# Performance work log

Hardware: AMD Instinct MI355X
Metric: run time of the kernel (lower is better)

The kernel has to match this reference:

```python
import jax, jax.numpy as jnp
from jax import lax

D_MODEL = 2048
BATCH = 4
SEQ = 8192
DEPTH = 1

GRID_W = 64
CTX_LEN = 256
NH_A = 8
DK_A = 128
DV_A = 256
QK_A = NH_A * DK_A
V_A = NH_A * DV_A
CONV_W = 3
CHUNK = 64
M_INIT = -1e30
NH_B = 16
NKV_B = 4
HD_B = 128
Q_B = NH_B * HD_B
KV_B = NKV_B * HD_B
ROT_HALF = HD_B // 2
ROPE_THETA = 10000.0
Q_BLOCK = 128
EPS = 1e-6
ALPHA = (2 * DEPTH) ** 0.25
BETA = (8 * DEPTH) ** -0.25
KV_WIDTHS = (2 * QK_A, V_A, 4 * NH_A, KV_B, KV_B)
N_KV = 2 * QK_A + V_A + 4 * NH_A + 2 * KV_B
OUT_WIDTHS = (V_A, V_A, Q_B, Q_B, 2 * D_MODEL)
N_IN = N_KV + 2 * V_A + 2 * Q_B + 2 * D_MODEL


def _split(p, widths, start=0):
    outs = []
    off = start
    for w in widths:
        outs.append(p[..., off:off + w])
        off += w
    return outs


def layer_norm(x, w=None, b=None):
    xf = x.astype(jnp.float32)
    mu = xf.mean(-1, keepdims=True)
    var = jnp.mean(jnp.square(xf - mu), -1, keepdims=True)
    y = (xf - mu) * lax.rsqrt(var + EPS)
    if w is not None:
        y = y * w.astype(jnp.float32) + b.astype(jnp.float32)
    return y.astype(x.dtype)


def rms_norm(x, w):
    xf = x.astype(jnp.float32)
    y = xf * lax.rsqrt(jnp.mean(jnp.square(xf), -1, keepdims=True) + EPS)
    return (y * w.astype(jnp.float32)).astype(x.dtype)


def dwconv_centred(x, w, b):
    T = x.shape[1]
    pad = CONV_W // 2
    xp = jnp.pad(x, ((0, 0), (pad, CONV_W - 1 - pad), (0, 0)))
    y = b
    for j in range(CONV_W):
        y = y + xp[:, j:j + T] * w[j]
    return y


def rope_tables(n):
    rows_n = n // GRID_W
    row = jnp.repeat(jnp.arange(rows_n), GRID_W).astype(jnp.float32)
    col = jnp.tile(jnp.arange(GRID_W), rows_n).astype(jnp.float32)
    inv = ROPE_THETA ** (-jnp.arange(0, ROT_HALF, 2, dtype=jnp.float32) / ROT_HALF)
    ang_r = row[:, None] * inv[None]
    ang_c = col[:, None] * inv[None]
    return (jnp.cos(ang_r), jnp.sin(ang_r), jnp.cos(ang_c), jnp.sin(ang_c))


def _rot(xh, cos, sin):
    h = xh.shape[-1] // 2
    x1, x2 = xh[..., :h], xh[..., h:]
    cos = cos[None, :, None, :]
    sin = sin[None, :, None, :]
    return jnp.concatenate([x1 * cos - x2 * sin, x1 * sin + x2 * cos], axis=-1)


def apply_rope_2d(x, rope):
    cr, sr, cc, sc = rope
    xf = x.astype(jnp.float32)
    y = jnp.concatenate([_rot(xf[..., :ROT_HALF], cr, sr),
                         _rot(xf[..., ROT_HALF:], cc, sc)], axis=-1)
    return y.astype(x.dtype)


def zero_state(b):
    return (jnp.zeros((b, NH_A, DV_A, DK_A), jnp.float32),
            jnp.zeros((b, NH_A, DK_A), jnp.float32),
            jnp.full((b, NH_A), M_INIT, jnp.float32))


def mlstm_chunked(q, k, v, log_i, log_f, state):
    B, T, H, _ = q.shape
    nc = T // CHUNK

    def to_chunks(a):
        a = a.reshape((B, nc, CHUNK, H) + a.shape[3:])
        return jnp.moveaxis(a, (1, 3), (0, 2))

    tril = jnp.tril(jnp.ones((CHUNK, CHUNK), bool))

    def step(carry, xs):
        C0, n0, m0 = carry
        qc, kc, vc, ic, fc = xs
        b = jnp.cumsum(fc, axis=-1)
        d = jnp.where(tril, b[..., :, None] - b[..., None, :] + ic[..., None, :], -jnp.inf)
        m_inter = b + m0[..., None]
        m = jnp.maximum(m_inter, d.max(-1))
        w = jnp.exp(d - m[..., None])
        a = jnp.exp(m_inter - m)
        s = jnp.einsum('bhjd,bhsd->bhjs', qc, kc) * w
        num = (a[..., None] * jnp.einsum('bhvd,bhjd->bhjv', C0, qc)
               + jnp.einsum('bhjs,bhsv->bhjv', s, vc))
        den = a * jnp.einsum('bhd,bhjd->bhj', n0, qc) + s.sum(-1)
        h = num / jnp.maximum(jnp.abs(den), jnp.exp(-m))[..., None]
        m_end = m[..., -1]
        w_end = jnp.exp(b[..., -1:] - b + ic - m_end[..., None])
        a_end = a[..., -1]
        C = a_end[..., None, None] * C0 + jnp.einsum('bhs,bhsv,bhsd->bhvd', w_end, vc, kc)
        n = a_end[..., None] * n0 + jnp.einsum('bhs,bhsd->bhd', w_end, kc)
        return (C, n, m_end), h

    xs = tuple(to_chunks(a) for a in (q, k, v, log_i, log_f))
    state, h = lax.scan(step, state, xs)
    h = jnp.moveaxis(h, (0, 2), (1, 3)).reshape(B, T, H, v.shape[-1])
    return h, state


def mlstm_final_state(k, v, log_i, log_f):
    b = jnp.cumsum(log_f, axis=1)
    g = b[:, -1:] - b + log_i
    m = g.max(axis=1)
    w = jnp.exp(g - m[:, None])
    C = jnp.einsum('bth,bthv,bthd->bhvd', w, v, k)
    n = jnp.einsum('bth,bthd->bhd', w, k)
    return (C, n, m)


def _flip(*arrs):
    return [jnp.flip(a, axis=1) for a in arrs]


def mlstm_inputs(qk_pre, v_a, if_a, conv_w, conv_b, b_if):
    B, T = v_a.shape[:2]
    qk = jax.nn.silu(dwconv_centred(qk_pre, conv_w, conv_b)).astype(jnp.float32)
    q = qk[..., :QK_A].reshape(B, T, NH_A, DK_A)
    k = qk[..., QK_A:].reshape(B, T, NH_A, DK_A) * (DK_A ** -0.5)
    v = v_a.astype(jnp.float32).reshape(B, T, NH_A, DV_A)
    gt = (if_a + b_if).astype(jnp.float32).reshape(B, T, 4, NH_A)
    fwd = (gt[:, :, 0], jax.nn.log_sigmoid(gt[:, :, 1]))
    bwd = (gt[:, :, 2], jax.nn.log_sigmoid(gt[:, :, 3]))
    return q, k, v, fwd, bwd


def attn_kv(k_b, v_b, k_norm_w, rope):
    B, T = k_b.shape[:2]
    k = rms_norm(k_b.reshape(B, T, NKV_B, HD_B), k_norm_w)
    if rope is not None:
        k = apply_rope_2d(k, rope)
    return k, v_b.reshape(B, T, NKV_B, HD_B)


def attend_blocks(q, k_all, v_all):
    B, S = q.shape[:2]
    G = NH_B // NKV_B
    nb = S // Q_BLOCK
    qb = q.reshape(B, nb, Q_BLOCK, NKV_B, G, HD_B).transpose(1, 0, 2, 3, 4, 5)
    scale = HD_B ** -0.5

    def one(qblk):
        s = jnp.einsum('bqkgd,btkd->bkgqt', qblk, k_all).astype(jnp.float32) * scale
        p = jax.nn.softmax(s, axis=-1).astype(v_all.dtype)
        return jnp.einsum('bkgqt,btkd->bqkgd', p, v_all)

    o = lax.map(one, qb)
    return o.transpose(1, 0, 2, 3, 4, 5).reshape(B, S, Q_B)


def branch_merge(h_a, o_attn, o_a, z_a, z_b, g_logits, mh_norm_w, w_ba, w_bb, w_out):
    B, T = h_a.shape[:2]
    h = rms_norm(h_a, mh_norm_w.reshape(NH_A, DV_A)).reshape(B, T, V_A)
    y_a = (jax.nn.sigmoid(o_a) * h * jax.nn.silu(z_a)) @ w_ba
    y_b = (o_attn * jax.nn.silu(z_b)) @ w_bb
    g_a, g_b = jnp.split(g_logits, 2, axis=-1)
    return (jax.nn.sigmoid(g_a) * y_a + jax.nn.sigmoid(g_b) * y_b) @ w_out


def trunk_layer(x, ctx, c, c_ctx, rope, w_mod, b_mod, w_in, b_if, conv_w, conv_b,
                mh_norm_w, q_norm_w, k_norm_w, w_ba, w_bb, w_out, ln_w, ln_b, update_ctx):
    B, S = x.shape[:2]
    T_c = ctx.shape[1]
    shift, scale, gate = [m[:, None, :] for m in jnp.split(jax.nn.silu(c) @ w_mod + b_mod, 3, axis=-1)]
    shift_c, scale_c, gate_c = jnp.split(jax.nn.silu(c_ctx) @ w_mod + b_mod, 3, axis=-1)
    u = layer_norm(x) * (1 + scale) + shift
    u_c = layer_norm(ctx) * (1 + scale_c) + shift_c
    p = u @ w_in
    p_c = u_c @ (w_in if update_ctx else w_in[:, :N_KV])

    qk_c, va_c, if_c, kb_c, vb_c = _split(p_c, KV_WIDTHS)
    qc, kc, vc, gf_c, gb_c = mlstm_inputs(qk_c, va_c, if_c, conv_w, conv_b, b_if)
    k_bc, v_bc = attn_kv(kb_c, vb_c, k_norm_w, None)
    if update_ctx:
        h_cf, st_f = mlstm_chunked(qc, kc, vc, *gf_c, zero_state(B))
        h_cb, st_b = mlstm_chunked(*_flip(qc, kc, vc, *gb_c), zero_state(B))
        h_c = (h_cf + jnp.flip(h_cb, axis=1)).astype(ctx.dtype)
        o_ac, z_ac, q_bc, z_bc, g_c = _split(p_c, OUT_WIDTHS, N_KV)
        q_bc = rms_norm(q_bc.reshape(B, T_c, NH_B, HD_B), q_norm_w)
        o_attn_c = attend_blocks(q_bc, k_bc, v_bc)
        out_c = branch_merge(h_c, o_attn_c, o_ac, z_ac, z_bc, g_c, mh_norm_w, w_ba, w_bb, w_out)
        ctx_new = layer_norm(ALPHA * ctx + gate_c * out_c, ln_w, ln_b)
    else:
        st_f = mlstm_final_state(kc, vc, *gf_c)
        st_b = mlstm_final_state(*_flip(kc, vc, *gb_c))
        ctx_new = ctx

    qk_l, va_l, if_l, kb_l, vb_l = _split(p, KV_WIDTHS)
    o_a, z_a, q_b, z_b, g_l = _split(p, OUT_WIDTHS, N_KV)
    ql, kl, vl, gf_l, gb_l = mlstm_inputs(qk_l, va_l, if_l, conv_w, conv_b, b_if)
    h_f, _ = mlstm_chunked(ql, kl, vl, *gf_l, st_f)
    h_b, _ = mlstm_chunked(*_flip(ql, kl, vl, *gb_l), st_b)
    h_l = (h_f + jnp.flip(h_b, axis=1)).astype(x.dtype)

    q_l = apply_rope_2d(rms_norm(q_b.reshape(B, S, NH_B, HD_B), q_norm_w), rope)
    k_bl, v_bl = attn_kv(kb_l, vb_l, k_norm_w, rope)
    k_all = jnp.concatenate([k_bc, k_bl], axis=1)
    v_all = jnp.concatenate([v_bc, v_bl], axis=1)
    o_attn = attend_blocks(q_l, k_all, v_all)

    out = branch_merge(h_l, o_attn, o_a, z_a, z_b, g_l, mh_norm_w, w_ba, w_bb, w_out)
    x_new = layer_norm(ALPHA * x + gate * out, ln_w, ln_b)
    return x_new, ctx_new


def setup_inputs(seed: int = 0) -> dict:
    key = jax.random.key(seed)
    ks = jax.random.split(key, 20)
    D = D_MODEL
    nrm = jax.random.normal
    b_if_i = 0.1 * nrm(ks[8], (DEPTH, 2, 1, NH_A))
    b_if_f = 3.0 + 0.5 * nrm(ks[9], (DEPTH, 2, 1, NH_A))
    b_if = jnp.concatenate([b_if_i, b_if_f], axis=2).reshape(DEPTH, 4 * NH_A)
    return {
# ... rest of the reference not shown
```

## Files before the change

### kernel.hip

```cpp
#include <hip/hip_runtime.h>
#include <hip/hip_cooperative_groups.h>
#include <cstdio>
#include <cstdint>
namespace cg = cooperative_groups;

constexpr int DM = 2048, NB = 4, SEQ = 8192, CTXL = 256;
constexpr int M_TOK = NB * SEQ, M_CTX = NB * CTXL, M_ALL = M_TOK + M_CTX;
constexpr int SKV = CTXL + SEQ;
constexpr int N_IN = 17440, N1P = 17664;
constexpr float LN_EPS = 1e-6f;
constexpr float ALPHA_DN = 1.189207115002721f;
constexpr int LDS_BYTES = 132 * 1024;

constexpr size_t SZ_W2 = (size_t)2048 * 2048 * 2;
constexpr size_t SZ_ALL = (size_t)M_ALL * 2048 * 2;
constexpr size_t SZ_TOK = (size_t)M_TOK * 2048 * 2;
constexpr size_t SZ_KV = (size_t)NB * SKV * 512 * 2;
constexpr size_t OFF_WT_BA = 0, OFF_WT_BB = SZ_W2, OFF_WT_OUT = 2 * SZ_W2;
constexpr size_t OFF_MOD = 3 * SZ_W2;
constexpr size_t OFF_ROPE = OFF_MOD + 131072;
constexpr size_t OFF_U = OFF_ROPE + 32768;
constexpr size_t OFF_QAKA = OFF_U;
constexpr size_t OFF_QKPRE = OFF_U + SZ_ALL;
constexpr size_t OFF_HF = OFF_QKPRE, OFF_MERGED = OFF_QKPRE;
// ... 190 lines not shown
          u32x4 w; w.x = cvt_pk_bf16(r[0], r[1]); w.y = cvt_pk_bf16(r[2], r[3]); w.z = cvt_pk_bf16(r[4], r[5]); w.w = cvt_pk_bf16(r[6], r[7]);
          *(u32x4*)(O + row * 2048) = w; }
      return;
    }
    bf16_t* O; int ld = 2048, act = 0; size_t rowbase = (size_t)pm * 256;
    if (pn < 8) { O = (bf16_t*)(ws + OFF_QKPRE) + pn * 256; }
    else if (pn < 16) { O = (bf16_t*)(ws + OFF_VA) + (pn - 8) * 256; }
    else if (pn < 18) { O = (bf16_t*)(ws + OFF_KBRAW) + (pn - 16) * 256; ld = 512; }
    else if (pn < 20) { O = (bf16_t*)(ws + OFF_VALL) + (pn - 18) * 256; ld = 512;
      rowbase = lat ? (size_t)(pm >> 5) * SKV + CTXL + (size_t)(pm & 31) * 256 : (size_t)(pm - 128) * SKV; }
    else { if (!lat) return;
      if (pn < 45) { O = (bf16_t*)(ws + OFF_QB) + (pn - 37) * 256; }
      else if (pn < 53) { O = (bf16_t*)(ws + OFF_ZB) + (pn - 45) * 256; act = 1; }
      else if (pn < 61) { O = (bf16_t*)dout + (pn - 53) * 256; act = 2; }
      else { O = (bf16_t*)dout + (size_t)M_TOK * 2048 + (pn - 61) * 256; act = 2; } }
#pragma unroll
    for (int ai = 0; ai < 2; ++ai)
#pragma unroll
      for (int m = 0; m < 4; ++m) { bf16_t* rowp = O + (rowbase + ai * 128 + rl + m * 16) * ld + cl;
#pragma unroll
        for (int bj = 0; bj < 2; ++bj) { f32x4 v0 = acc[ai][bj][m][0], v1 = acc[ai][bj][m][1];
          if (act == 1) {
#pragma unroll
            for (int e = 0; e < 4; ++e) { v0[e] = siluf_(v0[e]); v1[e] = siluf_(v1[e]); } }
          else if (act == 2) {
#pragma unroll
            for (int e = 0; e < 4; ++e) { v0[e] = sigmoidf_(v0[e]); v1[e] = sigmoidf_(v1[e]); } }
          u32x4 w; w.x = cvt_pk_bf16(v0[0], v0[1]); w.y = cvt_pk_bf16(v0[2], v0[3]); w.z = cvt_pk_bf16(v1[0], v1[1]); w.w = cvt_pk_bf16(v1[2], v1[3]);
          *(u32x4*)(rowp + bj * 128) = w; } }
  }
};
struct Epi2a {
  static constexpr bool PERM = true, AFTER_DRAIN = false;
  float* tmp; const bf16_t* sg;
  __device__ __forceinline__ void operator()(const f32x4 (&acc)[2][2][4][2], const pg8::Unit& u, int wr, int wc, int fr, int fq) const {
    const int col0 = u.pn * 256 + wc * 32 + 8 * fq;
#pragma unroll
    for (int ai = 0; ai < 2; ++ai)
#pragma unroll
      for (int m = 0; m < 4; ++m) { const size_t off = (size_t)(u.pm * 256 + ai * 128 + wr * 64 + fr + m * 16) * 2048 + col0;
#pragma unroll
        for (int bj = 0; bj < 2; ++bj) { const u32x4 s = *(const u32x4*)(sg + off + bj * 128);
          f32x4 a = acc[ai][bj][m][0], b = acc[ai][bj][m][1];
          a[0] *= bflo(s.x); a[1] *= bfhi(s.x); a[2] *= bflo(s.y); a[3] *= bfhi(s.y);
          b[0] *= bflo(s.z); b[1] *= bfhi(s.z); b[2] *= bflo(s.w); b[3] *= bfhi(s.w);
          *(f32x4*)(tmp + off + bj * 128) = a; *(f32x4*)(tmp + off + bj * 128 + 4) = b; } }
  }
};
struct Epi2b {
  static constexpr bool PERM = true, AFTER_DRAIN = false;
  const float* tmp; const bf16_t* sg; bf16_t* merged;
  __device__ __forceinline__ void operator()(const f32x4 (&acc)[2][2][4][2], const pg8::Unit& u, int wr, int wc, int fr, int fq) const {
    const int col0 = u.pn * 256 + wc * 32 + 8 * fq;
#pragma unroll
    for (int ai = 0; ai < 2; ++ai)
#pragma unroll
      for (int m = 0; m < 4; ++m) { const size_t off = (size_t)(u.pm * 256 + ai * 128 + wr * 64 + fr + m * 16) * 2048 + col0;
#pragma unroll
        for (int bj = 0; bj < 2; ++bj) { const u32x4 s = *(const u32x4*)(sg + off + bj * 128);
          const f32x4 t0 = *(const f32x4*)(tmp + off + bj * 128), t1 = *(const f32x4*)(tmp + off + bj * 128 + 4);
          f32x4 a = acc[ai][bj][m][0], b = acc[ai][bj][m][1];
          a[0] = t0[0] + a[0] * bflo(s.x); a[1] = t0[1] + a[1] * bfhi(s.x); a[2] = t0[2] + a[2] * bflo(s.y); a[3] = t0[3] + a[3] * bfhi(s.y);
          b[0] = t1[0] + b[0] * bflo(s.z); b[1] = t1[1] + b[1] * bfhi(s.z); b[2] = t1[2] + b[2] * bflo(s.w); b[3] = t1[3] + b[3] * bfhi(s.w);
          u32x4 w; w.x = cvt_pk_bf16(a[0], a[1]); w.y = cvt_pk_bf16(a[2], a[3]); w.z = cvt_pk_bf16(b[0], b[1]); w.w = cvt_pk_bf16(b[2], b[3]);
          *(u32x4*)(merged + off + bj * 128) = w; } }
  }
};
struct Epi3 {
  static constexpr bool PERM = false, AFTER_DRAIN = false;
  const float* x; const float* mod; float* y;
  __device__ __forceinline__ void operator()(const f32x4 (&acc)[2][2][4][2], const pg8::Unit& u, int wr, int wc, int fr, int fq) const {
    const int col0 = u.pn * 256 + wc * 32 + 4 * fq;
    const float* gate = mod + (size_t)(u.pm >> 5) * 6144 + 4096 + col0;
    f32x4 gv[2][2];
#pragma unroll
    for (int bj = 0; bj < 2; ++bj)
#pragma unroll
      for (int n = 0; n < 2; ++n) gv[bj][n] = *(const f32x4*)(gate + bj * 128 + n * 16);
#pragma unroll
    for (int ai = 0; ai < 2; ++ai)
#pragma unroll
      for (int m = 0; m < 4; ++m) { const size_t off = (size_t)(u.pm * 256 + ai * 128 + wr * 64 + fr + m * 16) * 2048 + col0;
#pragma unroll
        for (int bj = 0; bj < 2; ++bj)
#pragma unroll
          for (int n = 0; n < 2; ++n) { const f32x4 xv = *(const f32x4*)(x + off + bj * 128 + n * 16);
            *(f32x4*)(y + off + bj * 128 + n * 16) = xv * ALPHA_DN + gv[bj][n] * acc[ai][bj][m][n]; } }
  }
};

__device__ __forceinline__ int orig_col(int n) {
  if (n < 4096) return n;
  if (n < 4608) return 4128 + (n - 4096);
  if (n < 5120) return 4640 + (n - 4608);
  if (n < 5152) return 4096 + (n - 5120);
  if (n < 5376) return -1;
  if (n < 9472) { const int t = n - 5376, j = t >> 8, r = t & 255; return r < 128 ? 5152 + 128 * j + r : 7200 + 128 * j + (r - 128); }
  if (n < 11520) return 9248 + (n - 9472);
  if (n < 13568) return 11296 + (n - 11520);
  return 13344 + (n - 13568);
}
__device__ void phase0_prep(const Params& p, unsigned char* lds) {
  int tid_l = threadIdx.x; asm volatile("" : "+v"(tid_l)); const int tid = tid_l, wid = tid >> 6, lane = tid & 63;
  unsigned char* ws = p.ws;
  for (int idx = blockIdx.x * 512 + tid; idx < 4096; idx += gridDim.x * 512) {
    const int pos = idx >> 5, i = idx & 31; const float inv = powf(10000.0f, -(float)(2 * i) / 64.0f); const float ang = (float)pos * inv;
    float2 cs; cs.x = cosf(ang); cs.y = sinf(ang); ((float2*)(ws + OFF_ROPE))[idx] = cs; }
  float* sl = (float*)lds; float* red = sl + 5 * 2048; bool did = false;
  for (int it = blockIdx.x; it < 192; it += gridDim.x) {
    if (!did) { for (int i = tid; i < 5 * 2048; i += 512) { const int r = i >> 11, k = i & 2047; const float c = (r < 4) ? p.in[1][r * 2048 + k] : p.in[3][k]; sl[i] = c / (1.0f + expf(-c)); }
      __syncthreads(); did = true; }
    const int col = lane & 31, kh = lane >> 5, n = it * 32 + col;
    float a0 = 0.f, a1 = 0.f, a2 = 0.f, a3 = 0.f, a4 = 0.f;
    const float* wp = p.in[4] + (size_t)(wid * 256 + kh) * 6144 + n;
#pragma unroll 8
    for (int i = 0; i < 128; ++i) { const int k = wid * 256 + 2 * i + kh; const float w = wp[(size_t)(2 * i) * 6144];
      a0 += sl[k] * w; a1 += sl[2048 + k] * w; a2 += sl[4096 + k] * w; a3 += sl[6144 + k] * w; a4 += sl[8192 + k] * w; }
    a0 += __shfl_xor(a0, 32); a1 += __shfl_xor(a1, 32); a2 += __shfl_xor(a2, 32); a3 += __shfl_xor(a3, 32); a4 += __shfl_xor(a4, 32);
    if (kh == 0) { red[(wid * 5 + 0) * 32 + col] = a0; red[(wid * 5 + 1) * 32 + col] = a1; red[(wid * 5 + 2) * 32 + col] = a2; red[(wid * 5 + 3) * 32 + col] = a3; red[(wid * 5 + 4) * 32 + col] = a4; }
    __syncthreads();
    if (tid < 160) { const int r = tid >> 5, c = tid & 31; float s = 0.f;
// ... 254 lines not shown
  bf16_t* qo = Qb + (long)(wid * QBLK + 4 * hi) * LDQ + r32; const bf16_t* zo = qo + (long)((OFF_ZB - OFF_QB) / 2);
#pragma unroll
  for (int r = 0; r < 16; ++r) { const int ro = ((r & 3) + 8 * (r >> 2)) * LDQ;
    const float z0 = bf2f(zo[ro]), z1 = bf2f(zo[ro + 32]), z2 = bf2f(zo[ro + 64]), z3 = bf2f(zo[ro + 96]);
    const float v0 = o[0][r] * rli[r] * z0, v1 = o[1][r] * rli[r] * z1, v2 = o[2][r] * rli[r] * z2, v3 = o[3][r] * rli[r] * z3;
    qo[ro] = (bf16_t)(cvtpk(v0, v0) & 0xffffu); qo[ro + 32] = (bf16_t)(cvtpk(v1, v1) & 0xffffu); qo[ro + 64] = (bf16_t)(cvtpk(v2, v2) & 0xffffu); qo[ro + 96] = (bf16_t)(cvtpk(v3, v3) & 0xffffu);
    asm volatile("" ::: "memory"); }
#undef SLOAD
#undef SWRITE
#undef SWAIT
#undef RESC
}
}

namespace ml {
using att::crow; using att::cvtpk; using att::v_st; using att::v_rd_base; using att::v_rd_off; using att::tr_read;
constexpr int O_QS = 0, O_KS = 17408, O_C0 = 34816, O_KTR = 52224, O_VTR = 68608, O_SP = 84992, O_F = 94208;
constexpr int NCH = 132;
template <int KS> __device__ __forceinline__ bf16x8 trfrag(int vb) {
  const s16x4 l = tr_read<v_rd_off(0, KS, 0)>(vb), h = tr_read<v_rd_off(0, KS, 1)>(vb);
  asm volatile("s_waitcnt lgkmcnt(0)" ::: "memory"); SBAR();
  return PKLH(l, h);
}
__device__ __forceinline__ bf16x8 scale_frag(bf16x8 v, const float* we) {
  const u32x4 w = *reinterpret_cast<const u32x4*>(&v); float f[8]; unpack8(w, f);
  const float4 s0 = *(const float4*)we, s1 = *(const float4*)(we + 4);
  f[0] *= s0.x; f[1] *= s0.y; f[2] *= s0.z; f[3] *= s0.w; f[4] *= s1.x; f[5] *= s1.y; f[6] *= s1.z; f[7] *= s1.w;
  const u32x4 o = pack8(f); return *reinterpret_cast<const bf16x8*>(&o);
}
__device__ __forceinline__ int chunk_row0(int c, int b, bool rev) {
  if (!rev) return c < 4 ? M_TOK + b * CTXL + 64 * c : b * SEQ + 64 * (c - 4);
  return c < 4 ? M_TOK + b * CTXL + 64 * (3 - c) : b * SEQ + 64 * (131 - c);
}
__device__ void mlstm_scan(const Params& p, char* lds, int item) {
  int tid_l = threadIdx.x; asm volatile("" : "+v"(tid_l)); const int tid = tid_l, wid = __builtin_amdgcn_readfirstlane(tid >> 6), lane = tid & 63, r32 = lane & 31, hi = lane >> 5;
  const int dir = item & 1, vs = (item >> 1) & 3, bh = item >> 3, b = bh >> 3, h = bh & 7;
  const bool rev = dir != 0;
  const bf16_t* QK = (const bf16_t*)(p.ws + OFF_QAKA); const bf16_t* VA = (const bf16_t*)(p.ws + OFF_VA); const float* GT = (const float*)(p.ws + OFF_GATES);
  bf16_t* H = (bf16_t*)(p.ws + (rev ? OFF_HB : OFF_HF));
  float* F = (float*)(lds + O_F); float *G = F, *MX = F + 64, *A = F + 128, *EM = F + 192, *WE = F + 256, *NQ = F + 320, *RS = F + 384, *N0 = F + 512, *SC = F + 640;
  for (int i = tid; i < 64 * 272 / 4; i += 512) ((unsigned*)(lds + O_C0))[i] = 0u;
  if (tid < 128) N0[tid] = 0.f;
  f32x16 cacc = {}; f32x16 acc1 = {}; float nreg = 0.f, m0 = -1e30f;
  const float bi = p.in[7][dir * 16 + h], bfb = p.in[7][dir * 16 + 8 + h];
  const int qrow0 = tid >> 4, qc = (tid & 15) * 8, vrow = tid >> 3, vc = (tid & 7) * 8;
  const int jnat = 63 - lane; const bool flip = !rev;
  bf16x8 q0, q1, k0, k1, v0; float gi = 0.f, gf = 0.f;
  { const int R0 = chunk_row0(0, b, rev); const bf16_t* qp = QK + (size_t)(R0 + qrow0) * 2048 + h * 128 + qc;
    q0 = *(const bf16x8*)qp; q1 = *(const bf16x8*)(qp + 32 * 2048); k0 = *(const bf16x8*)(qp + 1024); k1 = *(const bf16x8*)(qp + 1024 + 32 * 2048);
    v0 = *(const bf16x8*)(VA + (size_t)(R0 + vrow) * 2048 + h * 256 + vs * 64 + vc);
    if (wid == 0) { gi = GT[(size_t)(R0 + (flip ? lane : jnat)) * 32 + dir * 16 + h]; gf = GT[(size_t)(R0 + (flip ? lane : jnat)) * 32 + dir * 16 + 8 + h]; } }
  const int w4 = wid & 3, t_hi = w4 >> 1, t_lo = w4 & 1;
  for (int c = 0; c < NCH; ++c) {
    const int R0 = chunk_row0(c, b, rev); const bool isctx = c < 4;
    __syncthreads();
    { const int ra = flip ? 63 - qrow0 : qrow0, rb = flip ? 31 - qrow0 : qrow0 + 32, rv = flip ? 63 - vrow : vrow;
    *(bf16x8*)(lds + O_QS + ra * 272 + qc * 2) = q0; *(bf16x8*)(lds + O_QS + rb * 272 + qc * 2) = q1;
    *(bf16x8*)(lds + O_KS + ra * 272 + qc * 2) = k0; *(bf16x8*)(lds + O_KS + rb * 272 + qc * 2) = k1;
    *(bf16x8*)(lds + O_KTR + v_st(ra, qc)) = k0; *(bf16x8*)(lds + O_KTR + v_st(rb, qc)) = k1;
    *(bf16x8*)(lds + O_VTR + v_st(rv, vc)) = v0; }
    const float gi_c = gi, gf_c = gf;
    if (c + 1 < NCH) { const int R1 = chunk_row0(c + 1, b, rev); const bf16_t* qp = QK + (size_t)(R1 + qrow0) * 2048 + h * 128 + qc;
      q0 = *(const bf16x8*)qp; q1 = *(const bf16x8*)(qp + 32 * 2048); k0 = *(const bf16x8*)(qp + 1024); k1 = *(const bf16x8*)(qp + 1024 + 32 * 2048);
      v0 = *(const bf16x8*)(VA + (size_t)(R1 + vrow) * 2048 + h * 256 + vs * 64 + vc);
      if (wid == 0) { gi = GT[(size_t)(R1 + (flip ? lane : jnat)) * 32 + dir * 16 + h]; gf = GT[(size_t)(R1 + (flip ? lane : jnat)) * 32 + dir * 16 + 8 + h]; } }
    if (wid == 0) {
      const float li = gi_c + bi, xf = gf_c + bfb; const float lf = fminf(xf, 0.f) - log1pf(__expf(-fabsf(xf)));
      float bb = lf;
#pragma unroll
      for (int o = 1; o < 64; o <<= 1) { const float t = __shfl_up(bb, o); if (lane >= o) bb += t; }
      const float g = li - bb; float cm = g;
#pragma unroll
      for (int o = 1; o < 64; o <<= 1) { const float t = __shfl_up(cm, o); if (lane >= o) cm = fmaxf(cm, t); }
      const float Mx = fmaxf(m0, cm), m = bb + Mx, a = __expf(m0 - Mx), em = __expf(-m);
      const float bL = __shfl(bb, 63), ML = __shfl(Mx, 63), aend = __shfl(a, 63);
      G[jnat] = g; MX[jnat] = Mx; A[jnat] = a; EM[jnat] = em; WE[jnat] = __expf(g - ML); if (lane == 0) SC[0] = aend;
      m0 = bL + ML;
    }
    __syncthreads();
    if (wid < 4) {
      f32x16 pS = {};
      const char* ka = lds + O_KS + (32 * t_hi + r32) * 272 + hi * 16; const char* qb = lds + O_QS + (32 * t_lo + r32) * 272 + hi * 16;
#pragma unroll
      for (int d0 = 0; d0 < 8; ++d0) pS = __builtin_amdgcn_mfma_f32_32x32x16_bf16(*(const bf16x8*)(ka + d0 * 32), *(const bf16x8*)(qb + d0 * 32), pS, 0, 0, 0);
      const int j = 32 * t_lo + r32; const float mxj = MX[j]; float ps = 0.f;
#pragma unroll
      for (int r = 0; r < 16; ++r) { const int s = 32 * t_hi + crow(r, hi); const bool ok = (s >= j);
        const float wv = ok ? __expf(G[s] - mxj) : 0.f; pS[r] *= wv; ps += pS[r]; }
      ps += __shfl_xor(ps, 32); if (hi == 0) RS[t_hi * 64 + j] = ps;
#pragma unroll
      for (int g4 = 0; g4 < 4; ++g4) { u32x2 w; w.x = cvtpk(pS[4 * g4], pS[4 * g4 + 1]); w.y = cvtpk(pS[4 * g4 + 2], pS[4 * g4 + 3]);
        *(u32x2*)(lds + O_SP + j * 144 + (32 * t_hi + 8 * g4 + 4 * hi) * 2) = w; }
    } else {
      acc1 = f32x16{};
      const char* ca = lds + O_C0 + (32 * t_hi + r32) * 272 + hi * 16; const char* qb = lds + O_QS + (32 * t_lo + r32) * 272 + hi * 16;
#pragma unroll
      for (int d0 = 0; d0 < 8; ++d0) acc1 = __builtin_amdgcn_mfma_f32_32x32x16_bf16(*(const bf16x8*)(ca + d0 * 32), *(const bf16x8*)(qb + d0 * 32), acc1, 0, 0, 0);
      const int t4 = tid - 256, jq = t4 >> 2, part = t4 & 3; float sum = 0.f;
      const char* qrow = lds + O_QS + jq * 272 + part * 64;
#pragma unroll
      for (int i = 0; i < 4; ++i) { float f[8]; unpack8(*(const u32x4*)(qrow + 16 * i), f);
#pragma unroll
        for (int e = 0; e < 8; ++e) sum += f[e] * N0[part * 32 + 8 * i + e]; }
      sum += __shfl_xor(sum, 1); sum += __shfl_xor(sum, 2); if (part == 0) NQ[jq] = sum;
    }
    __syncthreads();
    const float aend = SC[0];
    if (wid >= 4) {
      f32x16 acc2 = {};
      const int vbv = (int)(uintptr_t)(lds + O_VTR) + v_rd_base(lane) + t_hi * 512;
      const char* sb = lds + O_SP + (32 * t_lo + r32) * 144 + hi * 16;
      { const bf16x8 a = trfrag<0>(vbv); acc2 = __builtin_amdgcn_mfma_f32_32x32x16_bf16(a, *(const bf16x8*)(sb), acc2, 0, 0, 0); }
      { const bf16x8 a = trfrag<1>(vbv); acc2 = __builtin_amdgcn_mfma_f32_32x32x16_bf16(a, *(const bf16x8*)(sb + 32), acc2, 0, 0, 0); }
      { const bf16x8 a = trfrag<2>(vbv); acc2 = __builtin_amdgcn_mfma_f32_32x32x16_bf16(a, *(const bf16x8*)(sb + 64), acc2, 0, 0, 0); }
      { const bf16x8 a = trfrag<3>(vbv); acc2 = __builtin_amdgcn_mfma_f32_32x32x16_bf16(a, *(const bf16x8*)(sb + 96), acc2, 0, 0, 0); }
      const int j = 32 * t_lo + r32; const float aj = A[j]; const float den = aj * NQ[j] + RS[j] + RS[64 + j];
      const float inv = 1.0f / fmaxf(fabsf(den), EM[j]);
      if (!isctx) { bf16_t* hp = H + (size_t)(R0 + (flip ? 63 - j : j)) * 2048 + h * 256 + vs * 64 + 32 * t_hi + 4 * hi;
#pragma unroll
        for (int g4 = 0; g4 < 4; ++g4) { u32x2 w; w.x = cvtpk((aj * acc1[4 * g4] + acc2[4 * g4]) * inv, (aj * acc1[4 * g4 + 1] + acc2[4 * g4 + 1]) * inv);
          w.y = cvtpk((aj * acc1[4 * g4 + 2] + acc2[4 * g4 + 2]) * inv, (aj * acc1[4 * g4 + 3] + acc2[4 * g4 + 3]) * inv);
          *(u32x2*)(hp + 8 * g4) = w; } }
    }
    if (tid < 128) { float s = 0.f;
#pragma unroll 8
      for (int si = 0; si < 64; ++si) s += WE[si] * bf2f(*(const bf16_t*)(lds + O_KS + si * 272 + tid * 2));
      nreg = aend * nreg + s; N0[tid] = nreg; }
    { const int dt = wid & 3, vt2 = wid >> 2;
      const int kb = (int)(uintptr_t)(lds + O_KTR) + v_rd_base(lane) + dt * 512;
      const int vb2 = (int)(uintptr_t)(lds + O_VTR) + v_rd_base(lane) + vt2 * 512;
#pragma unroll
      for (int r = 0; r < 16; ++r) cacc[r] *= aend;
      { const bf16x8 a = trfrag<0>(kb); const bf16x8 bv = scale_frag(trfrag<0>(vb2), WE + 0 + 8 * hi); cacc = __builtin_amdgcn_mfma_f32_32x32x16_bf16(a, bv, cacc, 0, 0, 0); }
      { const bf16x8 a = trfrag<1>(kb); const bf16x8 bv = scale_frag(trfrag<1>(vb2), WE + 16 + 8 * hi); cacc = __builtin_amdgcn_mfma_f32_32x32x16_bf16(a, bv, cacc, 0, 0, 0); }
      { const bf16x8 a = trfrag<2>(kb); const bf16x8 bv = scale_frag(trfrag<2>(vb2), WE + 32 + 8 * hi); cacc = __builtin_amdgcn_mfma_f32_32x32x16_bf16(a, bv, cacc, 0, 0, 0); }
      { const bf16x8 a = trfrag<3>(kb); const bf16x8 bv = scale_frag(trfrag<3>(vb2), WE + 48 + 8 * hi); cacc = __builtin_amdgcn_mfma_f32_32x32x16_bf16(a, bv, cacc, 0, 0, 0); }
#pragma unroll
      for (int g4 = 0; g4 < 4; ++g4) { u32x2 w; w.x = cvtpk(cacc[4 * g4], cacc[4 * g4 + 1]); w.y = cvtpk(cacc[4 * g4 + 2], cacc[4 * g4 + 3]);
        *(u32x2*)(lds + O_C0 + (32 * vt2 + r32) * 272 + (32 * dt + 8 * g4 + 4 * hi) * 2) = w; }
    }
  }
  __syncthreads();
}
}

__device__ void phase4_mixers(const Params& p, char* lds) {
  for (int item = blockIdx.x; item < 256; item += gridDim.x) ml::mlstm_scan(p, lds, item);
  bf16_t* QB = (bf16_t*)(p.ws + OFF_QB);
  const bf16_t* KA = (const bf16_t*)(p.ws + OFF_KALL); const bf16_t* VAl = (const bf16_t*)(p.ws + OFF_VALL);
  for (int i = blockIdx.x; i < 2048; i += gridDim.x) {
    const int g = i >> 7, b = g >> 2, kvh = g & 3, hq = kvh * 4 + ((i >> 5) & 3), qb = i & 31;
    const size_t qoff = (size_t)(b * SEQ + qb * 256) * 2048 + hq * 128, koff = (size_t)b * SKV * 512 + kvh * 128;
    att::attn_dense_body(QB + qoff, KA + koff, VAl + koff, SKV, lds);
    __syncthreads();
  }
}

#define GRID_SYNC() do { asm volatile("s_waitcnt vmcnt(0) lgkmcnt(0)" ::: "memory"); grid.sync(); } while (0)
__global__ void __launch_bounds__(512, 2) fwd_megakernel(Params p) {
  extern __shared__ __attribute__((aligned(16))) unsigned char lds[];
  cg::grid_group grid = cg::this_grid();
  unsigned char* ws = p.ws;
  PG8_LAS unsigned char* lds3 = (PG8_LAS unsigned char*)lds;
  phase0_prep(p, lds);
  GRID_SYNC();
  phase1_ln_mod(p);
  GRID_SYNC();
  { pg8::Gemm g{(const bf16_t*)(ws + OFF_U), (const bf16_t*)(ws + OFF_WT_IN), M_ALL, N1P, 2048}; pg8::StaticOrder S; S.init(M_ALL, N1P, (int)gridDim.x, (int)blockIdx.x);
    Epi1 E{ws, (unsigned char*)p.out}; pg8::gemm_phase<Epi1, pg8::StaticOrder>(lds3, g, S, E); }
  GRID_SYNC();
  phase3_elem(p);
  GRID_SYNC();
  phase4_mixers(p, (char*)lds);
  GRID_SYNC();
  phase5_gate(p);
  GRID_SYNC();
  { pg8::Gemm g{(const bf16_t*)(ws + OFF_OZ), (const bf16_t*)(ws + OFF_WT_BA), M_TOK, 2048, 2048}; pg8::StaticOrder S; S.init(M_TOK, 2048, (int)gridDim.x, (int)blockIdx.x);
    Epi2a E{(float*)(ws + OFF_TMP), (const bf16_t*)p.out}; pg8::gemm_phase<Epi2a, pg8::StaticOrder>(lds3, g, S, E); }
  __syncthreads();
  { pg8::Gemm g{(const bf16_t*)(ws + OFF_QB), (const bf16_t*)(ws + OFF_WT_BB), M_TOK, 2048, 2048}; pg8::StaticOrder S; S.init(M_TOK, 2048, (int)gridDim.x, (int)blockIdx.x);
    Epi2b E{(const float*)(ws + OFF_TMP), (const bf16_t*)p.out + (size_t)M_TOK * 2048, (bf16_t*)(ws + OFF_MERGED)}; pg8::gemm_phase<Epi2b, pg8::StaticOrder>(lds3, g, S, E); }
  GRID_SYNC();
  { pg8::Gemm g{(const bf16_t*)(ws + OFF_MERGED), (const bf16_t*)(ws + OFF_WT_OUT), M_TOK, 2048, 2048}; pg8::StaticOrder S; S.init(M_TOK, 2048, (int)gridDim.x, (int)blockIdx.x);
    Epi3 E{p.in[0], (const float*)(ws + OFF_MOD), p.out}; pg8::gemm_phase<Epi3, pg8::StaticOrder>(lds3, g, S, E); }
  GRID_SYNC();
  phase8_final_ln(p);
}

extern "C" void kernel_launch(void* const* d_in, const int* in_sizes, int n_in, void* d_out, int out_size, void* d_ws, size_t ws_size, hipStream_t stream) {
  static int grid_blocks = 0;
  if (!grid_blocks) {
    if (n_in != 18 || out_size != M_TOK * DM || ws_size < WS_END) { fprintf(stderr, "kernel_launch: unexpected shapes (n_in %d out %d ws %zu need %zu)\n", n_in, out_size, ws_size, (size_t)WS_END); grid_blocks = -1; return; }
    int dev = 0, cus = 0, per_cu = 0;
    (void)hipGetDevice(&dev);
    (void)hipDeviceGetAttribute(&cus, hipDeviceAttributeMultiprocessorCount, dev);
    (void)hipFuncSetAttribute((const void*)fwd_megakernel, hipFuncAttributeMaxDynamicSharedMemorySize, LDS_BYTES);
    (void)hipOccupancyMaxActiveBlocksPerMultiprocessor(&per_cu, fwd_megakernel, 512, LDS_BYTES);
    if (per_cu < 1) per_cu = 1;
    grid_blocks = cus * per_cu;
  }
  if (grid_blocks < 0) return;
  Params p{};
  for (int i = 0; i < 18; ++i) p.in[i] = (const float*)d_in[i];
  p.out = (float*)d_out; p.ws = (unsigned char*)d_ws;
  void* args[] = {&p};
  hipError_t e = hipLaunchCooperativeKernel((void*)fwd_megakernel, dim3(grid_blocks), dim3(512), args, LDS_BYTES, stream);
  if (e != hipSuccess) fprintf(stderr, "cooperative launch failed: %s (grid %d)\n", hipGetErrorString(e), grid_blocks);
}
```

Measured before the change: 7.307 ms.

## Pipeline mLSTM gate scan, batch LDS transpose reads, bf16 branch temp, custom in-proj order

The mLSTM scan now computes the next chunk's gate prefix scan during the current chunk, using double-buffered gate scratch and gate loads issued two chunks ahead. It also defers H stores to the next iteration, batches the transposed LDS reads ahead of a single wait, and moves the normaliser reduction to waves 2-3. Separately, the branch-A temporary is stored as bf16 instead of fp32, halving that round-trip at the cost of precision. The input-projection GEMM gets a custom tile order that schedules the token tiles first and then the context row tiles. Together these aim to hide per-chunk latency and cut memory traffic, with some added register pressure and bf16 rounding error.

```diff
diff --git a/kernel.hip b/kernel.hip
--- a/kernel.hip
+++ b/kernel.hip
@@ -246,7 +246,7 @@
 };
 struct Epi2a {
   static constexpr bool PERM = true, AFTER_DRAIN = false;
-  float* tmp; const bf16_t* sg;
+  bf16_t* tmp; const bf16_t* sg;
   __device__ __forceinline__ void operator()(const f32x4 (&acc)[2][2][4][2], const pg8::Unit& u, int wr, int wc, int fr, int fq) const {
     const int col0 = u.pn * 256 + wc * 32 + 8 * fq;
 #pragma unroll
@@ -258,12 +258,13 @@
           f32x4 a = acc[ai][bj][m][0], b = acc[ai][bj][m][1];
           a[0] *= bflo(s.x); a[1] *= bfhi(s.x); a[2] *= bflo(s.y); a[3] *= bfhi(s.y);
           b[0] *= bflo(s.z); b[1] *= bfhi(s.z); b[2] *= bflo(s.w); b[3] *= bfhi(s.w);
-          *(f32x4*)(tmp + off + bj * 128) = a; *(f32x4*)(tmp + off + bj * 128 + 4) = b; } }
+          u32x4 w; w.x = cvt_pk_bf16(a[0], a[1]); w.y = cvt_pk_bf16(a[2], a[3]); w.z = cvt_pk_bf16(b[0], b[1]); w.w = cvt_pk_bf16(b[2], b[3]);
+          *(u32x4*)(tmp + off + bj * 128) = w; } }
   }
 };
 struct Epi2b {
   static constexpr bool PERM = true, AFTER_DRAIN = false;
-  const float* tmp; const bf16_t* sg; bf16_t* merged;
+  const bf16_t* tmp; const bf16_t* sg; bf16_t* merged;
   __device__ __forceinline__ void operator()(const f32x4 (&acc)[2][2][4][2], const pg8::Unit& u, int wr, int wc, int fr, int fq) const {
     const int col0 = u.pn * 256 + wc * 32 + 8 * fq;
 #pragma unroll
@@ -272,7 +273,7 @@
       for (int m = 0; m < 4; ++m) { const size_t off = (size_t)(u.pm * 256 + ai * 128 + wr * 64 + fr + m * 16) * 2048 + col0;
 #pragma unroll
         for (int bj = 0; bj < 2; ++bj) { const u32x4 s = *(const u32x4*)(sg + off + bj * 128);
-          const f32x4 t0 = *(const f32x4*)(tmp + off + bj * 128), t1 = *(const f32x4*)(tmp + off + bj * 128 + 4);
+          const u32x4 tw = *(const u32x4*)(tmp + off + bj * 128); const f32x4 t0 = {bflo(tw.x), bfhi(tw.x), bflo(tw.y), bfhi(tw.y)}, t1 = {bflo(tw.z), bfhi(tw.z), bflo(tw.w), bfhi(tw.w)};
           f32x4 a = acc[ai][bj][m][0], b = acc[ai][bj][m][1];
           a[0] = t0[0] + a[0] * bflo(s.x); a[1] = t0[1] + a[1] * bfhi(s.x); a[2] = t0[2] + a[2] * bflo(s.y); a[3] = t0[3] + a[3] * bfhi(s.y);
           b[0] = t1[0] + b[0] * bflo(s.z); b[1] = t1[1] + b[1] * bfhi(s.z); b[2] = t1[2] + b[2] * bflo(s.w); b[3] = t1[3] + b[3] * bfhi(s.w);
@@ -301,6 +302,17 @@
           for (int n = 0; n < 2; ++n) { const f32x4 xv = *(const f32x4*)(x + off + bj * 128 + n * 16);
             *(f32x4*)(y + off + bj * 128 + n * 16) = xv * ALPHA_DN + gv[bj][n] * acc[ai][bj][m][n]; } }
   }
+};
+
+struct InProjOrder {
+  pg8::StaticOrder base; int G, c;
+  __device__ void init(int G_, int c_) { base.init(M_TOK, N1P, G_, c_); G = G_; c = c_; }
+  __device__ bool next(int i, pg8::Unit& u) const {
+    const long L = (long)i * G + c; if (L < base.nwg) return base.next(i, u);
+    const int r = (int)(L - base.nwg); if (r >= 4 * 21) return false;
+    u.pm = 128 + (r & 3); u.pn = r >> 2; return true; }
+  __device__ __forceinline__ void a_ready(const pg8::Unit&) const {}
+  __device__ __forceinline__ void done(const pg8::Unit&) const {}
 };
 
 __device__ __forceinline__ int orig_col(int n) {
@@ -621,51 +633,55 @@
   if (!rev) return c < 4 ? M_TOK + b * CTXL + 64 * c : b * SEQ + 64 * (c - 4);
   return c < 4 ? M_TOK + b * CTXL + 64 * (3 - c) : b * SEQ + 64 * (131 - c);
 }
+__device__ __forceinline__ void gate_scan(float gi, float gf, float bi, float bfb, float& m0, float* S, int lane, int jn) {
+  const float li = gi + bi, xf = gf + bfb; const float lf = fminf(xf, 0.f) - log1pf(__expf(-fabsf(xf)));
+  float bb = lf;
+#pragma unroll
+  for (int o = 1; o < 64; o <<= 1) { const float t = __shfl_up(bb, o); if (lane >= o) bb += t; }
+  const float g = li - bb; float cm = g;
+#pragma unroll
+  for (int o = 1; o < 64; o <<= 1) { const float t = __shfl_up(cm, o); if (lane >= o) cm = fmaxf(cm, t); }
+  const float Mx = fmaxf(m0, cm), m = bb + Mx, a = __expf(m0 - Mx), em = __expf(-m);
+  const float bL = __shfl(bb, 63), ML = __shfl(Mx, 63), aend = __shfl(a, 63);
+  S[jn] = g; S[64 + jn] = Mx; S[128 + jn] = a; S[192 + jn] = em; S[256 + jn] = __expf(g - ML); if (lane == 0) S[320] = aend;
+  m0 = bL + ML;
+}
 __device__ void mlstm_scan(const Params& p, char* lds, int item) {
   int tid_l = threadIdx.x; asm volatile("" : "+v"(tid_l)); const int tid = tid_l, wid = __builtin_amdgcn_readfirstlane(tid >> 6), lane = tid & 63, r32 = lane & 31, hi = lane >> 5;
   const int dir = item & 1, vs = (item >> 1) & 3, bh = item >> 3, b = bh >> 3, h = bh & 7;
-  const bool rev = dir != 0;
+  const bool rev = dir != 0, flip = !rev;
   const bf16_t* QK = (const bf16_t*)(p.ws + OFF_QAKA); const bf16_t* VA = (const bf16_t*)(p.ws + OFF_VA); const float* GT = (const float*)(p.ws + OFF_GATES);
   bf16_t* H = (bf16_t*)(p.ws + (rev ? OFF_HB : OFF_HF));
-  float* F = (float*)(lds + O_F); float *G = F, *MX = F + 64, *A = F + 128, *EM = F + 192, *WE = F + 256, *NQ = F + 320, *RS = F + 384, *N0 = F + 512, *SC = F + 640;
+  float* F = (float*)(lds + O_F); float *NQ = F + 768, *RS = F + 832, *N0 = F + 960;
   for (int i = tid; i < 64 * 272 / 4; i += 512) ((unsigned*)(lds + O_C0))[i] = 0u;
   if (tid < 128) N0[tid] = 0.f;
   f32x16 cacc = {}; f32x16 acc1 = {}; float nreg = 0.f, m0 = -1e30f;
   const float bi = p.in[7][dir * 16 + h], bfb = p.in[7][dir * 16 + 8 + h];
   const int qrow0 = tid >> 4, qc = (tid & 15) * 8, vrow = tid >> 3, vc = (tid & 7) * 8;
-  const int jnat = 63 - lane; const bool flip = !rev;
-  bf16x8 q0, q1, k0, k1, v0; float gi = 0.f, gf = 0.f;
+  const int jnat = 63 - lane, jg = flip ? lane : jnat;
+  bf16x8 q0, q1, k0, k1, v0; float gi1 = 0.f, gf1 = 0.f, gi2 = 0.f, gf2 = 0.f;
+  u32x2 hw0 = {0u, 0u}, hw1 = {0u, 0u}, hw2 = {0u, 0u}, hw3 = {0u, 0u}; bf16_t* hpend = nullptr;
   { const int R0 = chunk_row0(0, b, rev); const bf16_t* qp = QK + (size_t)(R0 + qrow0) * 2048 + h * 128 + qc;
     q0 = *(const bf16x8*)qp; q1 = *(const bf16x8*)(qp + 32 * 2048); k0 = *(const bf16x8*)(qp + 1024); k1 = *(const bf16x8*)(qp + 1024 + 32 * 2048);
     v0 = *(const bf16x8*)(VA + (size_t)(R0 + vrow) * 2048 + h * 256 + vs * 64 + vc);
-    if (wid == 0) { gi = GT[(size_t)(R0 + (flip ? lane : jnat)) * 32 + dir * 16 + h]; gf = GT[(size_t)(R0 + (flip ? lane : jnat)) * 32 + dir * 16 + 8 + h]; } }
+    if (wid == 0) { const float g0i = GT[(size_t)(R0 + jg) * 32 + dir * 16 + h], g0f = GT[(size_t)(R0 + jg) * 32 + dir * 16 + 8 + h];
+      const int R1 = chunk_row0(1, b, rev); gi1 = GT[(size_t)(R1 + jg) * 32 + dir * 16 + h]; gf1 = GT[(size_t)(R1 + jg) * 32 + dir * 16 + 8 + h];
+      gate_scan(g0i, g0f, bi, bfb, m0, F, lane, jnat); } }
   const int w4 = wid & 3, t_hi = w4 >> 1, t_lo = w4 & 1;
   for (int c = 0; c < NCH; ++c) {
     const int R0 = chunk_row0(c, b, rev); const bool isctx = c < 4;
+    float* S = F + (c & 1) * 384; float *G = S, *MX = S + 64, *A = S + 128, *EM = S + 192, *WE = S + 256;
     __syncthreads();
     { const int ra = flip ? 63 - qrow0 : qrow0, rb = flip ? 31 - qrow0 : qrow0 + 32, rv = flip ? 63 - vrow : vrow;
     *(bf16x8*)(lds + O_QS + ra * 272 + qc * 2) = q0; *(bf16x8*)(lds + O_QS + rb * 272 + qc * 2) = q1;
     *(bf16x8*)(lds + O_KS + ra * 272 + qc * 2) = k0; *(bf16x8*)(lds + O_KS + rb * 272 + qc * 2) = k1;
     *(bf16x8*)(lds + O_KTR + v_st(ra, qc)) = k0; *(bf16x8*)(lds + O_KTR + v_st(rb, qc)) = k1;
     *(bf16x8*)(lds + O_VTR + v_st(rv, vc)) = v0; }
-    const float gi_c = gi, gf_c = gf;
+    if (hpend) { *(u32x2*)(hpend) = hw0; *(u32x2*)(hpend + 8) = hw1; *(u32x2*)(hpend + 16) = hw2; *(u32x2*)(hpend + 24) = hw3; hpend = nullptr; }
     if (c + 1 < NCH) { const int R1 = chunk_row0(c + 1, b, rev); const bf16_t* qp = QK + (size_t)(R1 + qrow0) * 2048 + h * 128 + qc;
       q0 = *(const bf16x8*)qp; q1 = *(const bf16x8*)(qp + 32 * 2048); k0 = *(const bf16x8*)(qp + 1024); k1 = *(const bf16x8*)(qp + 1024 + 32 * 2048);
-      v0 = *(const bf16x8*)(VA + (size_t)(R1 + vrow) * 2048 + h * 256 + vs * 64 + vc);
-      if (wid == 0) { gi = GT[(size_t)(R1 + (flip ? lane : jnat)) * 32 + dir * 16 + h]; gf = GT[(size_t)(R1 + (flip ? lane : jnat)) * 32 + dir * 16 + 8 + h]; } }
-    if (wid == 0) {
-      const float li = gi_c + bi, xf = gf_c + bfb; const float lf = fminf(xf, 0.f) - log1pf(__expf(-fabsf(xf)));
-      float bb = lf;
-#pragma unroll
-      for (int o = 1; o < 64; o <<= 1) { const float t = __shfl_up(bb, o); if (lane >= o) bb += t; }
-      const float g = li - bb; float cm = g;
-#pragma unroll
-      for (int o = 1; o < 64; o <<= 1) { const float t = __shfl_up(cm, o); if (lane >= o) cm = fmaxf(cm, t); }
-      const float Mx = fmaxf(m0, cm), m = bb + Mx, a = __expf(m0 - Mx), em = __expf(-m);
-      const float bL = __shfl(bb, 63), ML = __shfl(Mx, 63), aend = __shfl(a, 63);
-      G[jnat] = g; MX[jnat] = Mx; A[jnat] = a; EM[jnat] = em; WE[jnat] = __expf(g - ML); if (lane == 0) SC[0] = aend;
-      m0 = bL + ML;
-    }
+      v0 = *(const bf16x8*)(VA + (size_t)(R1 + vrow) * 2048 + h * 256 + vs * 64 + vc); }
+    if (wid == 0 && c + 2 < NCH) { const int R2 = chunk_row0(c + 2, b, rev); gi2 = GT[(size_t)(R2 + jg) * 32 + dir * 16 + h]; gf2 = GT[(size_t)(R2 + jg) * 32 + dir * 16 + 8 + h]; }
     __syncthreads();
     if (wid < 4) {
       f32x16 pS = {};
@@ -675,7 +691,7 @@
       const int j = 32 * t_lo + r32; const float mxj = MX[j]; float ps = 0.f;
 #pragma unroll
       for (int r = 0; r < 16; ++r) { const int s = 32 * t_hi + crow(r, hi); const bool ok = (s >= j);
-        const float wv = ok ? __expf(G[s] - mxj) : 0.f; pS[r] *= wv; ps += pS[r]; }
+        const float arg = ok ? (G[s] - mxj) : -1e30f; const float wv = __builtin_amdgcn_exp2f(arg * 1.4426950408889634f); pS[r] *= wv; ps += pS[r]; }
       ps += __shfl_xor(ps, 32); if (hi == 0) RS[t_hi * 64 + j] = ps;
 #pragma unroll
       for (int g4 = 0; g4 < 4; ++g4) { u32x2 w; w.x = cvtpk(pS[4 * g4], pS[4 * g4 + 1]); w.y = cvtpk(pS[4 * g4 + 2], pS[4 * g4 + 3]);
@@ -694,41 +710,52 @@
       sum += __shfl_xor(sum, 1); sum += __shfl_xor(sum, 2); if (part == 0) NQ[jq] = sum;
     }
     __syncthreads();
-    const float aend = SC[0];
+    const float aend = S[320];
+    if (wid == 0 && c + 1 < NCH) { gate_scan(gi1, gf1, bi, bfb, m0, F + ((c + 1) & 1) * 384, lane, jnat); gi1 = gi2; gf1 = gf2; }
     if (wid >= 4) {
       f32x16 acc2 = {};
       const int vbv = (int)(uintptr_t)(lds + O_VTR) + v_rd_base(lane) + t_hi * 512;
       const char* sb = lds + O_SP + (32 * t_lo + r32) * 144 + hi * 16;
-      { const bf16x8 a = trfrag<0>(vbv); acc2 = __builtin_amdgcn_mfma_f32_32x32x16_bf16(a, *(const bf16x8*)(sb), acc2, 0, 0, 0); }
-      { const bf16x8 a = trfrag<1>(vbv); acc2 = __builtin_amdgcn_mfma_f32_32x32x16_bf16(a, *(const bf16x8*)(sb + 32), acc2, 0, 0, 0); }
-      { const bf16x8 a = trfrag<2>(vbv); acc2 = __builtin_amdgcn_mfma_f32_32x32x16_bf16(a, *(const bf16x8*)(sb + 64), acc2, 0, 0, 0); }
-      { const bf16x8 a = trfrag<3>(vbv); acc2 = __builtin_amdgcn_mfma_f32_32x32x16_bf16(a, *(const bf16x8*)(sb + 96), acc2, 0, 0, 0); }
+      const s16x4 l0 = tr_read<v_rd_off(0, 0, 0)>(vbv), h0 = tr_read<v_rd_off(0, 0, 1)>(vbv), l1 = tr_read<v_rd_off(0, 1, 0)>(vbv), h1 = tr_read<v_rd_off(0, 1, 1)>(vbv);
+      const s16x4 l2 = tr_read<v_rd_off(0, 2, 0)>(vbv), h2 = tr_read<v_rd_off(0, 2, 1)>(vbv), l3 = tr_read<v_rd_off(0, 3, 0)>(vbv), h3 = tr_read<v_rd_off(0, 3, 1)>(vbv);
+      const bf16x8 s0 = *(const bf16x8*)(sb), s1 = *(const bf16x8*)(sb + 32), s2 = *(const bf16x8*)(sb + 64), s3 = *(const bf16x8*)(sb + 96);
+      asm volatile("s_waitcnt lgkmcnt(0)" ::: "memory"); SBAR();
+      acc2 = __builtin_amdgcn_mfma_f32_32x32x16_bf16(PKLH(l0, h0), s0, acc2, 0, 0, 0);
+      acc2 = __builtin_amdgcn_mfma_f32_32x32x16_bf16(PKLH(l1, h1), s1, acc2, 0, 0, 0);
+      acc2 = __builtin_amdgcn_mfma_f32_32x32x16_bf16(PKLH(l2, h2), s2, acc2, 0, 0, 0);
+      acc2 = __builtin_amdgcn_mfma_f32_32x32x16_bf16(PKLH(l3, h3), s3, acc2, 0, 0, 0);
       const int j = 32 * t_lo + r32; const float aj = A[j]; const float den = aj * NQ[j] + RS[j] + RS[64 + j];
       const float inv = 1.0f / fmaxf(fabsf(den), EM[j]);
-      if (!isctx) { bf16_t* hp = H + (size_t)(R0 + (flip ? 63 - j : j)) * 2048 + h * 256 + vs * 64 + 32 * t_hi + 4 * hi;
-#pragma unroll
-        for (int g4 = 0; g4 < 4; ++g4) { u32x2 w; w.x = cvtpk((aj * acc1[4 * g4] + acc2[4 * g4]) * inv, (aj * acc1[4 * g4 + 1] + acc2[4 * g4 + 1]) * inv);
-          w.y = cvtpk((aj * acc1[4 * g4 + 2] + acc2[4 * g4 + 2]) * inv, (aj * acc1[4 * g4 + 3] + acc2[4 * g4 + 3]) * inv);
-          *(u32x2*)(hp + 8 * g4) = w; } }
+      if (!isctx) { hpend = H + (size_t)(R0 + (flip ? 63 - j : j)) * 2048 + h * 256 + vs * 64 + 32 * t_hi + 4 * hi;
+#define HPK(g4) (u32x2){cvtpk((aj * acc1[4 * g4] + acc2[4 * g4]) * inv, (aj * acc1[4 * g4 + 1] + acc2[4 * g4 + 1]) * inv), cvtpk((aj * acc1[4 * g4 + 2] + acc2[4 * g4 + 2]) * inv, (aj * acc1[4 * g4 + 3] + acc2[4 * g4 + 3]) * inv)}
+        hw0 = HPK(0); hw1 = HPK(1); hw2 = HPK(2); hw3 = HPK(3);
+#undef HPK
+      }
     }
-    if (tid < 128) { float s = 0.f;
+    if (wid == 2 || wid == 3) { const int d = tid - 128; float s = 0.f;
 #pragma unroll 8
-      for (int si = 0; si < 64; ++si) s += WE[si] * bf2f(*(const bf16_t*)(lds + O_KS + si * 272 + tid * 2));
-      nreg = aend * nreg + s; N0[tid] = nreg; }
+      for (int si = 0; si < 64; ++si) s += WE[si] * bf2f(*(const bf16_t*)(lds + O_KS + si * 272 + d * 2));
+      nreg = aend * nreg + s; N0[d] = nreg; }
     { const int dt = wid & 3, vt2 = wid >> 2;
       const int kb = (int)(uintptr_t)(lds + O_KTR) + v_rd_base(lane) + dt * 512;
       const int vb2 = (int)(uintptr_t)(lds + O_VTR) + v_rd_base(lane) + vt2 * 512;
+      const s16x4 kl0 = tr_read<v_rd_off(0, 0, 0)>(kb), kh0 = tr_read<v_rd_off(0, 0, 1)>(kb), kl1 = tr_read<v_rd_off(0, 1, 0)>(kb), kh1 = tr_read<v_rd_off(0, 1, 1)>(kb);
+      const s16x4 kl2 = tr_read<v_rd_off(0, 2, 0)>(kb), kh2 = tr_read<v_rd_off(0, 2, 1)>(kb), kl3 = tr_read<v_rd_off(0, 3, 0)>(kb), kh3 = tr_read<v_rd_off(0, 3, 1)>(kb);
+      const s16x4 vl0 = tr_read<v_rd_off(0, 0, 0)>(vb2), vh0 = tr_read<v_rd_off(0, 0, 1)>(vb2), vl1 = tr_read<v_rd_off(0, 1, 0)>(vb2), vh1 = tr_read<v_rd_off(0, 1, 1)>(vb2);
+      const s16x4 vl2 = tr_read<v_rd_off(0, 2, 0)>(vb2), vh2 = tr_read<v_rd_off(0, 2, 1)>(vb2), vl3 = tr_read<v_rd_off(0, 3, 0)>(vb2), vh3 = tr_read<v_rd_off(0, 3, 1)>(vb2);
+      asm volatile("s_waitcnt lgkmcnt(0)" ::: "memory"); SBAR();
 #pragma unroll
       for (int r = 0; r < 16; ++r) cacc[r] *= aend;
-      { const bf16x8 a = trfrag<0>(kb); const bf16x8 bv = scale_frag(trfrag<0>(vb2), WE + 0 + 8 * hi); cacc = __builtin_amdgcn_mfma_f32_32x32x16_bf16(a, bv, cacc, 0, 0, 0); }
-      { const bf16x8 a = trfrag<1>(kb); const bf16x8 bv = scale_frag(trfrag<1>(vb2), WE + 16 + 8 * hi); cacc = __builtin_amdgcn_mfma_f32_32x32x16_bf16(a, bv, cacc, 0, 0, 0); }
-      { const bf16x8 a = trfrag<2>(kb); const bf16x8 bv = scale_frag(trfrag<2>(vb2), WE + 32 + 8 * hi); cacc = __builtin_amdgcn_mfma_f32_32x32x16_bf16(a, bv, cacc, 0, 0, 0); }
-      { const bf16x8 a = trfrag<3>(kb); const bf16x8 bv = scale_frag(trfrag<3>(vb2), WE + 48 + 8 * hi); cacc = __builtin_amdgcn_mfma_f32_32x32x16_bf16(a, bv, cacc, 0, 0, 0); }
+      cacc = __builtin_amdgcn_mfma_f32_32x32x16_bf16(PKLH(kl0, kh0), scale_frag(PKLH(vl0, vh0), WE + 0 + 8 * hi), cacc, 0, 0, 0);
+      cacc = __builtin_amdgcn_mfma_f32_32x32x16_bf16(PKLH(kl1, kh1), scale_frag(PKLH(vl1, vh1), WE + 16 + 8 * hi), cacc, 0, 0, 0);
+      cacc = __builtin_amdgcn_mfma_f32_32x32x16_bf16(PKLH(kl2, kh2), scale_frag(PKLH(vl2, vh2), WE + 32 + 8 * hi), cacc, 0, 0, 0);
+      cacc = __builtin_amdgcn_mfma_f32_32x32x16_bf16(PKLH(kl3, kh3), scale_frag(PKLH(vl3, vh3), WE + 48 + 8 * hi), cacc, 0, 0, 0);
 #pragma unroll
       for (int g4 = 0; g4 < 4; ++g4) { u32x2 w; w.x = cvtpk(cacc[4 * g4], cacc[4 * g4 + 1]); w.y = cvtpk(cacc[4 * g4 + 2], cacc[4 * g4 + 3]);
         *(u32x2*)(lds + O_C0 + (32 * vt2 + r32) * 272 + (32 * dt + 8 * g4 + 4 * hi) * 2) = w; }
     }
   }
+  if (hpend) { *(u32x2*)(hpend) = hw0; *(u32x2*)(hpend + 8) = hw1; *(u32x2*)(hpend + 16) = hw2; *(u32x2*)(hpend + 24) = hw3; }
   __syncthreads();
 }
 }
@@ -755,8 +782,8 @@
   GRID_SYNC();
   phase1_ln_mod(p);
   GRID_SYNC();
-  { pg8::Gemm g{(const bf16_t*)(ws + OFF_U), (const bf16_t*)(ws + OFF_WT_IN), M_ALL, N1P, 2048}; pg8::StaticOrder S; S.init(M_ALL, N1P, (int)gridDim.x, (int)blockIdx.x);
-    Epi1 E{ws, (unsigned char*)p.out}; pg8::gemm_phase<Epi1, pg8::StaticOrder>(lds3, g, S, E); }
+  { pg8::Gemm g{(const bf16_t*)(ws + OFF_U), (const bf16_t*)(ws + OFF_WT_IN), M_ALL, N1P, 2048}; InProjOrder S; S.init((int)gridDim.x, (int)blockIdx.x);
+    Epi1 E{ws, (unsigned char*)p.out}; pg8::gemm_phase<Epi1, InProjOrder>(lds3, g, S, E); }
   GRID_SYNC();
   phase3_elem(p);
   GRID_SYNC();
@@ -765,10 +792,10 @@
   phase5_gate(p);
   GRID_SYNC();
   { pg8::Gemm g{(const bf16_t*)(ws + OFF_OZ), (const bf16_t*)(ws + OFF_WT_BA), M_TOK, 2048, 2048}; pg8::StaticOrder S; S.init(M_TOK, 2048, (int)gridDim.x, (int)blockIdx.x);
-    Epi2a E{(float*)(ws + OFF_TMP), (const bf16_t*)p.out}; pg8::gemm_phase<Epi2a, pg8::StaticOrder>(lds3, g, S, E); }
+    Epi2a E{(bf16_t*)(ws + OFF_TMP), (const bf16_t*)p.out}; pg8::gemm_phase<Epi2a, pg8::StaticOrder>(lds3, g, S, E); }
   __syncthreads();
   { pg8::Gemm g{(const bf16_t*)(ws + OFF_QB), (const bf16_t*)(ws + OFF_WT_BB), M_TOK, 2048, 2048}; pg8::StaticOrder S; S.init(M_TOK, 2048, (int)gridDim.x, (int)blockIdx.x);
-    Epi2b E{(const float*)(ws + OFF_TMP), (const bf16_t*)p.out + (size_t)M_TOK * 2048, (bf16_t*)(ws + OFF_MERGED)}; pg8::gemm_phase<Epi2b, pg8::StaticOrder>(lds3, g, S, E); }
+    Epi2b E{(const bf16_t*)(ws + OFF_TMP), (const bf16_t*)p.out + (size_t)M_TOK * 2048, (bf16_t*)(ws + OFF_MERGED)}; pg8::gemm_phase<Epi2b, pg8::StaticOrder>(lds3, g, S, E); }
   GRID_SYNC();
   { pg8::Gemm g{(const bf16_t*)(ws + OFF_MERGED), (const bf16_t*)(ws + OFF_WT_OUT), M_TOK, 2048, 2048}; pg8::StaticOrder S; S.init(M_TOK, 2048, (int)gridDim.x, (int)blockIdx.x);
     Epi3 E{p.in[0], (const float*)(ws + OFF_MOD), p.out}; pg8::gemm_phase<Epi3, pg8::StaticOrder>(lds3, g, S, E); }
```

Measured after the change: 7.137 ms. -2.3%, faster.
